# Optimization experiments

Hardware: AMD Instinct MI355X
Metric: run time of the kernel (lower is better)

## Reference

```python
import math
import jax, jax.numpy as jnp
from jax import lax
import numpy as np

D_MODEL = 2048
BATCH = 8
SEQ = 2048
DEPTH = 2
DEC_BATCH = 8
DEC_SEQ = 4096

HEAD_DIM = 128
GRID_W = 64
Q_BLOCK = 128
EPS = 1e-6
NEG_INF = -1e30

A_HEADS = D_MODEL // (4 * HEAD_DIM)
B_HEADS = D_MODEL // (2 * HEAD_DIM)
NA_KH_MAX = 8
NA_KW = 16
C_PATTERNS = ((128, 1), (512, 4), (2048, 16))
C_HEADS_PER_GROUP = D_MODEL // (4 * HEAD_DIM)
C_HEADS = len(C_PATTERNS) * C_HEADS_PER_GROUP
D_HEADS = 3 * D_MODEL // (4 * HEAD_DIM)
D_KV_HEADS = D_HEADS // 3
ROPE_THETA = 10000.0
ROPE_ROW_DIMS = HEAD_DIM // 2
ROPE_COL_DIMS = HEAD_DIM - ROPE_ROW_DIMS
FFN_HIDDEN = ((8 * D_MODEL + 3 * 256 - 1) // (3 * 256)) * 256

A_W = A_HEADS * 2 * HEAD_DIM
B_W = B_HEADS * HEAD_DIM
EV_IN = 3 * A_W + 3 * B_W
EV_OUT = A_W + B_W
C_W = C_HEADS * HEAD_DIM
DQ_W = D_HEADS * HEAD_DIM
DKV_W = D_KV_HEADS * HEAD_DIM
OD_IN = 3 * C_W + DQ_W + 2 * DKV_W
OD_OUT = C_HEADS_PER_GROUP * HEAD_DIM + DQ_W
N_EVEN = (DEPTH + 1) // 2
N_ODD = DEPTH // 2


def rms_norm(x, g):
    xf = x.astype(jnp.float32)
    y = xf * lax.rsqrt(jnp.mean(xf * xf, axis=-1, keepdims=True) + EPS)
    return (y * g.astype(jnp.float32)).astype(x.dtype)


def alibi_slopes(n):
    return jnp.asarray([2.0 ** (-8.0 * (i + 1) / n) for i in range(n)], dtype=jnp.float32)


def lambda_init_fn(layer_idx):
    return 0.8 - 0.6 * math.exp(-0.3 * layer_idx)


def diff_attention(q, k, v, lam, slopes):
    B, H, S, _, hd = q.shape
    nblk = S // Q_BLOCK
    scale = hd ** -0.5
    kpos = jnp.arange(S)
    qblocks = q.reshape(B, H, nblk, Q_BLOCK, 2, hd).transpose(2, 0, 1, 3, 4, 5)

    def block(args):
        qi, bi = args
        s = jnp.einsum("bhqcd,bhkcd->bhcqk", qi, k, preferred_element_type=jnp.float32) * scale
        qpos = bi * Q_BLOCK + jnp.arange(Q_BLOCK)
        dist = jnp.abs(qpos[:, None] - kpos[None, :]).astype(jnp.float32)
        s = s - (slopes[:, None, None] * dist)[None, :, None]
        p = jax.nn.softmax(s, axis=-1)
        a = p[:, :, 0] - lam * p[:, :, 1]
        return jnp.einsum("bhqk,bhkd->bhqd", a.astype(v.dtype), v)

    o = lax.map(block, (qblocks, jnp.arange(nblk)))
    return o.transpose(1, 2, 0, 3, 4).reshape(B, H, S, 2 * hd)


def neighbourhood_attention(q, k, v, rpb):
    B, H, S, hd = q.shape
    rows = S // GRID_W
    kh = min(NA_KH_MAX, rows)
    scale = hd ** -0.5
    qg = q.reshape(B, H, rows, GRID_W, hd)
    kg = k.reshape(B, H, rows, GRID_W, hd)
    vg = v.reshape(B, H, rows, GRID_W, hd)
    c = jnp.arange(GRID_W)
    c0 = jnp.clip(c - NA_KW // 2, 0, GRID_W - NA_KW)
    col_mask = (c[None, :] >= c0[:, None]) & (c[None, :] < c0[:, None] + NA_KW)
    dc = jnp.clip(c[None, :] - c[:, None], 1 - NA_KW, NA_KW - 1) + NA_KW - 1
    rpb_cols = jnp.take(rpb, dc, axis=2)

    def row_block(r):
        r0 = jnp.clip(r - kh // 2, 0, rows - kh)
        qr = lax.dynamic_index_in_dim(qg, r, axis=2, keepdims=False)
        kr = lax.dynamic_slice_in_dim(kg, r0, kh, axis=2)
        vr = lax.dynamic_slice_in_dim(vg, r0, kh, axis=2)
        s = jnp.einsum("bhqd,bhiwd->bhqiw", qr, kr, preferred_element_type=jnp.float32) * scale
        dr = r0 + jnp.arange(kh) - r + NA_KH_MAX - 1
        bias = jnp.take(rpb_cols, dr, axis=1).transpose(0, 2, 1, 3)
        s = jnp.where(col_mask[:, None, :], s + bias[None], NEG_INF)
        p = jax.nn.softmax(s.reshape(B, H, GRID_W, kh * GRID_W), axis=-1).reshape(s.shape)
        return jnp.einsum("bhqiw,bhiwd->bhqd", p.astype(v.dtype), vr)

    o = lax.map(row_block, jnp.arange(rows))
    return o.transpose(1, 2, 0, 3, 4).reshape(B, H, S, hd)


def dilated_group(q, k, v, dil, radius, slopes):
    B, H, S, hd = q.shape
    L = S // dil
    scale = hd ** -0.5

    def split(a):
        return a.reshape(B, H, L, dil, hd).transpose(0, 1, 3, 2, 4)

    qs, ks, vs = split(q), split(k), split(v)
    qb = min(Q_BLOCK, L)
    nblk = -(-L // qb)
    Lp = nblk * qb
    qs = jnp.pad(qs, ((0, 0), (0, 0), (0, 0), (0, Lp - L), (0, 0)))
    kpad = ((0, 0), (0, 0), (0, 0), (radius, radius + Lp - L), (0, 0))
    kp, vp = jnp.pad(ks, kpad), jnp.pad(vs, kpad)
    band = jnp.arange(nblk)[:, None] * qb + jnp.arange(qb + 2 * radius)[None, :]
    kb = jnp.take(kp, band, axis=3)
    vb = jnp.take(vp, band, axis=3)
    qbk = qs.reshape(B, H, dil, nblk, qb, hd)
    s = jnp.einsum("bhrnqd,bhrnkd->bhrnqk", qbk, kb, preferred_element_type=jnp.float32) * scale
    qm = jnp.arange(nblk)[:, None] * qb + jnp.arange(qb)[None, :]
    km = band - radius
    rel = km[:, None, :] - qm[:, :, None]
    valid = (jnp.abs(rel) <= radius) & (km[:, None, :] >= 0) & (km[:, None, :] < L)
    dist = (dil * jnp.abs(rel)).astype(jnp.float32)
    bias = -slopes[:, None, None, None] * dist
    s = jnp.where(valid, s + bias[None, :, None], NEG_INF)
    lse = jax.nn.logsumexp(s, axis=-1)
    p = jnp.exp(s - lse[..., None])
    o = jnp.einsum("bhrnqk,bhrnkd->bhrnqd", p.astype(v.dtype), vb)
    o = o.reshape(B, H, dil, Lp, hd)[:, :, :, :L].transpose(0, 1, 3, 2, 4).reshape(B, H, S, hd)
    lse = lse.reshape(B, H, dil, Lp)[:, :, :, :L].transpose(0, 1, 3, 2).reshape(B, H, S)
    return o, lse


def axial_rope(S):
    t = jnp.arange(S)
    row = (t // GRID_W).astype(jnp.float32)
    col = (t % GRID_W).astype(jnp.float32)
    f_row = ROPE_THETA ** (-jnp.arange(0, ROPE_ROW_DIMS, 2, dtype=jnp.float32) / ROPE_ROW_DIMS)
    f_col = ROPE_THETA ** (-jnp.arange(0, ROPE_COL_DIMS, 2, dtype=jnp.float32) / ROPE_COL_DIMS)
    ang = jnp.concatenate([row[:, None] * f_row[None, :], col[:, None] * f_col[None, :]], axis=-1)
    return jnp.cos(ang), jnp.sin(ang)


def apply_rope(x, cos, sin):
    xf = x.astype(jnp.float32).reshape(x.shape[:-1] + (x.shape[-1] // 2, 2))
    x0, x1 = xf[..., 0], xf[..., 1]
    y = jnp.stack([x0 * cos - x1 * sin, x0 * sin + x1 * cos], axis=-1)
    return y.reshape(x.shape).astype(x.dtype)


def gqa_attention(q, k, v):
    B, Hq, S, hd = q.shape
    Hkv = k.shape[1]
    G = Hq // Hkv
    nblk = S // Q_BLOCK
    scale = hd ** -0.5
    qblocks = q.reshape(B, Hkv, G, nblk, Q_BLOCK, hd).transpose(3, 0, 1, 2, 4, 5)

    def block(qi):
        s = jnp.einsum("bkgqd,bksd->bkgqs", qi, k, preferred_element_type=jnp.float32) * scale
        p = jax.nn.softmax(s, axis=-1)
        return jnp.einsum("bkgqs,bksd->bkgqd", p.astype(v.dtype), v)

    o = lax.map(block, qblocks)
    return o.transpose(1, 2, 3, 0, 4, 5).reshape(B, Hq, S, hd)


def heads(a, n):
    B, S, _ = a.shape
    return a.reshape(B, S, n, -1).transpose(0, 2, 1, 3)


def even_mixer(h, w_in, lam_vec, subln_g, rpb, w_out, lambda_init):
    B, S, _ = h.shape
    proj = h @ w_in
    cuts = np.cumsum([A_W, A_W, A_W, B_W, B_W]).tolist()
    qa, ka, va, qn, kn, vn = jnp.split(proj, cuts, axis=-1)
    qa = qa.reshape(B, S, A_HEADS, 2, HEAD_DIM).transpose(0, 2, 1, 3, 4)
    ka = ka.reshape(B, S, A_HEADS, 2, HEAD_DIM).transpose(0, 2, 1, 3, 4)
    va = heads(va, A_HEADS)
    lv = lam_vec.astype(jnp.float32)
    lam = jnp.exp(jnp.sum(lv[0] * lv[1])) - jnp.exp(jnp.sum(lv[2] * lv[3])) + lambda_init
    oa = diff_attention(qa, ka, va, lam, alibi_slopes(A_HEADS))
    oa = rms_norm(oa, subln_g) * (1.0 - lambda_init)
    oa = oa.transpose(0, 2, 1, 3).reshape(B, S, A_W)
    ob = neighbourhood_attention(heads(qn, B_HEADS), heads(kn, B_HEADS), heads(vn, B_HEADS), rpb)
    ob = ob.transpose(0, 2, 1, 3).reshape(B, S, B_W)
    return jnp.concatenate([oa, ob], axis=-1) @ w_out


def odd_mixer(h, w_in, qk_norm_g, w_out):
    B, S, _ = h.shape
    proj = h @ w_in
    cuts = np.cumsum([C_W, C_W, C_W, DQ_W, DKV_W]).tolist()
    qc, kc, vc, qd, kd, vd = jnp.split(proj, cuts, axis=-1)
    ng = len(C_PATTERNS)
    qc = qc.reshape(B, S, ng, C_HEADS_PER_GROUP, HEAD_DIM)
    kc = kc.reshape(B, S, ng, C_HEADS_PER_GROUP, HEAD_DIM)
    vc = vc.reshape(B, S, ng, C_HEADS_PER_GROUP, HEAD_DIM)
    slopes = alibi_slopes(C_HEADS).reshape(ng, C_HEADS_PER_GROUP)
    outs, lses = [], []
    for g, (win, dil) in enumerate(C_PATTERNS):
        o, l = dilated_group(qc[:, :, g].transpose(0, 2, 1, 3), kc[:, :, g].transpose(0, 2, 1, 3),
                             vc[:, :, g].transpose(0, 2, 1, 3), dil, win // (2 * dil), slopes[g])
        outs.append(o)
        lses.append(l)
    alpha = jax.nn.softmax(jnp.stack(lses, axis=0), axis=0)
    oc = jnp.sum(alpha[..., None] * jnp.stack(outs, axis=0).astype(jnp.float32), axis=0).astype(h.dtype)
    oc = oc.transpose(0, 2, 1, 3).reshape(B, S, C_HEADS_PER_GROUP * HEAD_DIM)
    cos, sin = axial_rope(S)
    qd = apply_rope(rms_norm(heads(qd, D_HEADS), qk_norm_g[0]), cos, sin)
    kd = apply_rope(rms_norm(heads(kd, D_KV_HEADS), qk_norm_g[1]), cos, sin)
    od = gqa_attention(qd, kd, heads(vd, D_KV_HEADS))
    od = od.transpose(0, 2, 1, 3).reshape(B, S, DQ_W)
    return jnp.concatenate([oc, od], axis=-1) @ w_out


def swiglu(h, w_gate, w_up, w_down):
    return (jax.nn.silu(h @ w_gate) * (h @ w_up)) @ w_down


def trunk(x, attn_norm_g, ev_w_in, ev_lambda, ev_subln_g, ev_rpb, ev_w_out,
          od_w_in, od_qk_norm_g, od_w_out, ffn_norm_g, ffn_w_gate, ffn_w_up, ffn_w_down,
          final_norm_g):
    h = x
    for i in range(DEPTH):
        hn = rms_norm(h, attn_norm_g[i])
        j = i // 2
        if i % 2 == 0:
            h = h + even_mixer(hn, ev_w_in[j], ev_lambda[j], ev_subln_g[j], ev_rpb[j],
                               ev_w_out[j], lambda_init_fn(i))
        else:
            h = h + odd_mixer(hn, od_w_in[j], od_qk_norm_g[j], od_w_out[j])
        h = h + swiglu(rms_norm(h, ffn_norm_g[i]), ffn_w_gate[i], ffn_w_up[i], ffn_w_down[i])
    return rms_norm(h, final_norm_g)


def setup_inputs(seed: int = 0) -> dict:
    key = jax.random.key(seed)
    ks = jax.random.split(key, 17)
    f32 = jnp.float32

    def nrm(k, shape, scale):
        return jax.random.normal(k, shape, f32) * scale

    D = D_MODEL
    return {
        "x_prompt": nrm(ks[0], (BATCH, SEQ, D), 1.0),
        "x_sample": nrm(ks[1], (DEC_BATCH, DEC_SEQ, D), 1.0),
# ... rest of the reference not shown
```

## Files before the change

kernel.hip:

```cpp
#include <hip/hip_runtime.h>
#include <hip/hip_cooperative_groups.h>
#include <cstdio>
#include <cstdint>
namespace cg = cooperative_groups;

typedef unsigned short bf16_t;
typedef short bf16x8 __attribute__((ext_vector_type(8)));
typedef short s16x4 __attribute__((ext_vector_type(4)));
typedef float f32x4 __attribute__((ext_vector_type(4)));
typedef float f32x16 __attribute__((ext_vector_type(16)));
typedef unsigned u32x4 __attribute__((ext_vector_type(4)));
typedef unsigned u32x2 __attribute__((ext_vector_type(2)));

constexpr int DM = 2048, FF = 5632, TCMAX = 32768, NCHUNK = 2;
constexpr int EVN = 6144, ODN = 7168;
constexpr float EPS = 1e-6f;
constexpr int NTHREADS = 512;

constexpr size_t SZ_WINE = (size_t)EVN * DM * 2, SZ_WOUT = (size_t)DM * DM * 2, SZ_WINO = (size_t)ODN * DM * 2;
constexpr size_t SZ_WGU = (size_t)2 * FF * DM * 2, SZ_WD = (size_t)DM * FF * 2;
constexpr size_t OFF_WINE = 0;
constexpr size_t OFF_WOUTE = OFF_WINE + SZ_WINE;
constexpr size_t OFF_WINO = OFF_WOUTE + SZ_WOUT;
constexpr size_t OFF_WOUTO = OFF_WINO + SZ_WINO;
// ... 285 lines not shown
    if (!has_next) break;
#pragma unroll
    for (int a = 0; a < 2; ++a)
#pragma unroll
      for (int b = 0; b < 2; ++b)
#pragma unroll
        for (int m = 0; m < 4; ++m)
#pragma unroll
          for (int n = 0; n < 2; ++n) acc[a][b][m][n] = (f32x4){0.f, 0.f, 0.f, 0.f};
    cpm = npm; cpn = npn; cA = nA; cB = nB; ++ui;
    if (wr == 1) PG8_BAR;
  }
  PG8_WAIT_V(0);
  PG8_BAR;
#undef PG8_SA
#undef PG8_SB
#undef PG8_STAGE
#undef PG8_LDA
#undef PG8_LDB
#undef PG8_MMA
#undef PG8_WAIT_V
#undef PG8_WAIT_L
#undef PG8_BAR
#undef PG8_SCHED
}

constexpr float SCALE = 0.088388347648318440f;
constexpr float THR = 8.f;
constexpr float M_INIT = -30000.f, MASKV = -1.0e9f;
constexpr int KVBLK = 64;
constexpr size_t SHM_V = KVBLK * 128 * 2, SHM_K = KVBLK * 128 * 2;
constexpr size_t ATT_TBL_OFF = 2 * SHM_V + 2 * SHM_K + 8 * 64 * 4;
#define KSWZ(row, colB) ((row) * 256 + ((colB) ^ (((row) & 7) << 4)))
#define SBAR() __builtin_amdgcn_sched_barrier(0)
__device__ __forceinline__ int crow(int r, int hi) { return (r & 3) + 8 * (r >> 2) + 4 * hi; }

__device__ __forceinline__ void partialSM(f32x16& p0, f32x16& p1, float& m_reg, float& mn, float& alpha) {
  constexpr float C = SCALE * 1.4426950408889634f;
  float pmax = p0[0];
#pragma unroll
  for (int r = 1; r < 16; ++r) pmax = fmaxf(pmax, p0[r]);
#pragma unroll
  for (int r = 0; r < 16; ++r) pmax = fmaxf(pmax, p1[r]);
  { auto rr = __builtin_amdgcn_permlane32_swap(__float_as_uint(pmax), __float_as_uint(pmax), false, false);
    pmax = fmaxf(__uint_as_float(rr[0]), __uint_as_float(rr[1])); }
  if (__builtin_expect(__all(pmax - m_reg <= THR / SCALE), 1)) { mn = m_reg; alpha = 1.f; }
  else { mn = fmaxf(m_reg, pmax); alpha = __builtin_amdgcn_exp2f((m_reg - mn) * C); m_reg = mn; }
  const float mnC = -mn * C;
#pragma unroll
  for (int r = 0; r < 16; ++r) p0[r] = fmaf(p0[r], C, mnC);
#pragma unroll
  for (int r = 0; r < 16; ++r) p1[r] = fmaf(p1[r], C, mnC);
#pragma unroll
  for (int r = 0; r < 16; ++r) p0[r] = __builtin_amdgcn_exp2f(p0[r]);
}
__device__ __forceinline__ void finishSM(f32x16& p0, f32x16& p1, float alpha, float& l_reg, bf16x8& pa0, bf16x8& pa1, bf16x8& pa2, bf16x8& pa3) {
#pragma unroll
  for (int r = 0; r < 16; ++r) p1[r] = __builtin_amdgcn_exp2f(p1[r]);
  float ps = 0;
#pragma unroll
  for (int r = 0; r < 16; ++r) ps += p0[r];
#pragma unroll
  for (int r = 0; r < 16; ++r) ps += p1[r];
  { auto rr = __builtin_amdgcn_permlane32_swap(__float_as_uint(ps), __float_as_uint(ps), false, false);
    ps = __uint_as_float(rr[0]) + __uint_as_float(rr[1]); }
  l_reg = l_reg * alpha + ps;
#define PK4(P, BASE, OUT) do { unsigned a0 = cvtpk(P[BASE + 0], P[BASE + 1]), a1 = cvtpk(P[BASE + 2], P[BASE + 3]);   \
    unsigned b0 = cvtpk(P[BASE + 4], P[BASE + 5]), b1 = cvtpk(P[BASE + 6], P[BASE + 7]);                              \
    auto r0 = __builtin_amdgcn_permlane32_swap(a0, b0, false, false); auto r1 = __builtin_amdgcn_permlane32_swap(a1, b1, false, false); \
    u32x4 w = {r0[0], r1[0], r0[1], r1[1]}; OUT = *reinterpret_cast<bf16x8*>(&w); } while (0)
  PK4(p0, 0, pa0); PK4(p0, 8, pa1); PK4(p1, 0, pa2); PK4(p1, 8, pa3);
#undef PK4
}
__device__ __forceinline__ bool partialSM_z(f32x16& p0, f32x16& p1, float& m_reg, float& mn, float& alpha) {
  constexpr float C = SCALE * 1.4426950408889634f;
  float pmax = p0[0];
#pragma unroll
  for (int r = 1; r < 16; ++r) pmax = fmaxf(pmax, p0[r]);
#pragma unroll
  for (int r = 0; r < 16; ++r) pmax = fmaxf(pmax, p1[r]);
  { auto rr = __builtin_amdgcn_permlane32_swap(__float_as_uint(pmax), __float_as_uint(pmax), false, false);
    pmax = fmaxf(__uint_as_float(rr[0]), __uint_as_float(rr[1])); }
  const bool allz = __all(pmax - m_reg < -140.f / C);
  if (__builtin_expect(__all(pmax - m_reg <= THR / SCALE), 1)) { mn = m_reg; alpha = 1.f; }
  else { mn = fmaxf(m_reg, pmax); alpha = __builtin_amdgcn_exp2f((m_reg - mn) * C); m_reg = mn; }
  const float mnC = -mn * C;
#pragma unroll
  for (int r = 0; r < 16; ++r) p0[r] = fmaf(p0[r], C, mnC);
#pragma unroll
  for (int r = 0; r < 16; ++r) p1[r] = fmaf(p1[r], C, mnC);
#pragma unroll
  for (int r = 0; r < 16; ++r) p0[r] = __builtin_amdgcn_exp2f(p0[r]);
  return allz;
}
__device__ __forceinline__ void partialSM_fix(f32x16& p0, f32x16& p1, const float m_reg) {
  constexpr float C = SCALE * 1.4426950408889634f;
  const float mnC = -m_reg * C;
#pragma unroll
  for (int r = 0; r < 16; ++r) p0[r] = fmaf(p0[r], C, mnC);
#pragma unroll
  for (int r = 0; r < 16; ++r) p1[r] = fmaf(p1[r], C, mnC);
#pragma unroll
  for (int r = 0; r < 16; ++r) p0[r] = __builtin_amdgcn_exp2f(p0[r]);
}
__device__ __forceinline__ void finishSM_fix(f32x16& p0, f32x16& p1, bf16x8& pa0, bf16x8& pa1, bf16x8& pa2, bf16x8& pa3) {
#pragma unroll
  for (int r = 0; r < 16; ++r) p1[r] = __builtin_amdgcn_exp2f(p1[r]);
#define PK4(P, BASE, OUT) do { unsigned a0 = cvtpk(P[BASE + 0], P[BASE + 1]), a1 = cvtpk(P[BASE + 2], P[BASE + 3]);   \
    unsigned b0 = cvtpk(P[BASE + 4], P[BASE + 5]), b1 = cvtpk(P[BASE + 6], P[BASE + 7]);                              \
    auto r0 = __builtin_amdgcn_permlane32_swap(a0, b0, false, false); auto r1 = __builtin_amdgcn_permlane32_swap(a1, b1, false, false); \
    u32x4 w = {r0[0], r1[0], r0[1], r1[1]}; OUT = *reinterpret_cast<bf16x8*>(&w); } while (0)
  PK4(p0, 0, pa0); PK4(p0, 8, pa1); PK4(p1, 0, pa2); PK4(p1, 8, pa3);
#undef PK4
}
__device__ __forceinline__ void qkt(f32x16& p0, f32x16& p1, const bf16_t* Ks, const bf16x8* qr, int r32, int hi) {
  p0 = f32x16{}; p1 = f32x16{};
#pragma unroll
  for (int d0 = 0; d0 < 8; ++d0) { const int cb = (d0 * 16 + hi * 8) * 2;
    const bf16x8 b0 = *reinterpret_cast<const bf16x8*>((const char*)Ks + KSWZ(r32, cb));
    const bf16x8 b1 = *reinterpret_cast<const bf16x8*>((const char*)Ks + KSWZ(32 + r32, cb));
    p0 = __builtin_amdgcn_mfma_f32_32x32x16_bf16(b0, qr[d0], p0, 0, 0, 0);
    p1 = __builtin_amdgcn_mfma_f32_32x32x16_bf16(b1, qr[d0], p1, 0, 0, 0); }
}
__device__ __forceinline__ int v_st(int k, int c) { const int kk = (k & ~0xC) | ((k & 4) << 1) | ((k & 8) >> 1); return ((kk >> 3) * 4 + (c >> 5)) * 512 + ((kk & 7) * 32 + (c & 31)) * 2; }
__device__ __forceinline__ int v_rd_base(int lane) { return ((lane & 3) << 3) | (((lane >> 2) & 3) << 6) | (((lane >> 4) & 1) << 5) | (((lane >> 5) & 1) << 8); }
constexpr int v_rd_off(int d0, int ks, int half) { return d0 * 512 + ks * 4096 + half * 2048; }
template <int OFF> __device__ __forceinline__ s16x4 tr_read(int vb) {
  s16x4 r; asm volatile("ds_read_b64_tr_b16 %0, %1 offset:%2" : "=&v"(r) : "v"(vb), "i"(OFF) : "memory"); return r;
}
template <int D0> __device__ __forceinline__ void pv_one(f32x16& od, int vb, bf16x8 pa0, bf16x8 pa1, bf16x8 pa2, bf16x8 pa3) {
  const s16x4 l0 = tr_read<v_rd_off(D0, 0, 0)>(vb), h0 = tr_read<v_rd_off(D0, 0, 1)>(vb), l1 = tr_read<v_rd_off(D0, 1, 0)>(vb), h1 = tr_read<v_rd_off(D0, 1, 1)>(vb);
  const s16x4 l2 = tr_read<v_rd_off(D0, 2, 0)>(vb), h2 = tr_read<v_rd_off(D0, 2, 1)>(vb), l3 = tr_read<v_rd_off(D0, 3, 0)>(vb), h3 = tr_read<v_rd_off(D0, 3, 1)>(vb);
  asm volatile("s_waitcnt lgkmcnt(0)" ::: "memory"); SBAR();
#define PK(L, H) (bf16x8){L[0], L[1], L[2], L[3], H[0], H[1], H[2], H[3]}
  od = __builtin_amdgcn_mfma_f32_32x32x16_bf16(pa0, PK(l0, h0), od, 0, 0, 0);
  od = __builtin_amdgcn_mfma_f32_32x32x16_bf16(pa1, PK(l1, h1), od, 0, 0, 0);
  od = __builtin_amdgcn_mfma_f32_32x32x16_bf16(pa2, PK(l2, h2), od, 0, 0, 0);
  od = __builtin_amdgcn_mfma_f32_32x32x16_bf16(pa3, PK(l3, h3), od, 0, 0, 0);
#undef PK
}
__device__ __forceinline__ void pv_d0(f32x16* o, int vb, bf16x8 pa0, bf16x8 pa1, bf16x8 pa2, bf16x8 pa3) {
  pv_one<0>(o[0], vb, pa0, pa1, pa2, pa3); pv_one<1>(o[1], vb, pa0, pa1, pa2, pa3); pv_one<2>(o[2], vb, pa0, pa1, pa2, pa3); pv_one<3>(o[3], vb, pa0, pa1, pa2, pa3);
}

struct AttnArgs {
  const bf16_t* Q; const bf16_t* K; const bf16_t* V; bf16_t* O; float* lse;
  int ldq, ldk, ldo, ldl;
  int q0, kt0, nt;
  int lL, ldil;
  float nsl;
  int rows;
  const float* qg = nullptr;
};

template <int MODE>
__device__ __forceinline__ void apply_bias(f32x16& p0, f32x16& p1, const int kt, const int rho_q, const int hi, const float nsl, const int lL,
                                           const float* tbl, const int qrow_g, const int qc, const int r0, const int c0) {
  if constexpr (MODE == 1 || MODE == 2) {
    const float fd = (float)(kt - rho_q + 4 * hi);
    bool tile_ok = true;
    if constexpr (MODE == 2) tile_ok = ((kt >> lL) == (rho_q >> lL));
#pragma unroll
    for (int r = 0; r < 16; ++r) {
      const float c = (float)((r & 3) + 8 * (r >> 2));
      const float d0 = fabsf(fd + c), d1 = fabsf(fd + (c + 32.f));
      float v0 = fmaf(nsl, d0, p0[r]), v1 = fmaf(nsl, d1, p1[r]);
// ... 9 lines not shown
    for (int r = 0; r < 16; ++r) {
      const int cc = (r & 3) + 8 * (r >> 2);
      const float b0 = trow[cc], b1 = trow[cc + 32];
      p0[r] = (mlo & (1u << cc)) ? p0[r] + b0 : MASKV; p1[r] = (mhi & (1u << cc)) ? p1[r] + b1 : MASKV;
    }
  }
}

template <int MODE, int FIX = 0>
__device__ __forceinline__ void attn_body(const AttnArgs a, char* lds, float& m_io, float& l_io, unsigned long long& zmask) {
  const int tid = otid(), wid = __builtin_amdgcn_readfirstlane(tid >> 6), lane = tid & 63, r32 = lane & 31, hi = lane >> 5;
  bf16_t* V_lds = (bf16_t*)lds; bf16_t* K_lds = (bf16_t*)(lds + 2 * SHM_V);
  float* wsl = (float*)(lds + 2 * SHM_V + 2 * SHM_K) + wid * 64; float* li_l = wsl; float* al_l = wsl + 32;
  const float* tbl = (const float*)(lds + ATT_TBL_OFF);
  float m_reg = FIX ? m_io : M_INIT, l_reg = FIX ? l_io : 0.f; f32x16 o[4] = {}; bf16x8 qr[8];
  const int Lm = (1 << a.lL) - 1, lL = a.lL, ldil = a.ldil;
#define TOK(rho) ((((rho) & Lm) << ldil) + ((rho) >> lL))
  const int rho_q = a.q0 + wid * 32 + r32;
  const bf16_t* Qw = a.Q + (long)TOK(rho_q) * a.ldq + hi * 8;
#pragma unroll
  for (int d0 = 0; d0 < 8; ++d0) qr[d0] = *reinterpret_cast<const bf16x8*>(Qw + d0 * 16);
  if constexpr (MODE == 0) {
    float ssq = 0.f;
#pragma unroll
    for (int d0 = 0; d0 < 8; ++d0) { const u32x4 w = *reinterpret_cast<const u32x4*>(&qr[d0]);
#pragma unroll
      for (int k = 0; k < 4; ++k) { const float x0 = bflo(w[k]), x1 = bfhi(w[k]); ssq += x0 * x0 + x1 * x1; } }
    { auto rr = __builtin_amdgcn_permlane32_swap(__float_as_uint(ssq), __float_as_uint(ssq), false, false);
      ssq = __uint_as_float(rr[0]) + __uint_as_float(rr[1]); }
    const float rs = rsqrtf(ssq * (1.f / 128.f) + EPS);
    const int pos = rho_q & (a.rows - 1);
    const float prow = (float)(pos >> 6), pcol = (float)(pos & 63);
#pragma unroll
    for (int d0 = 0; d0 < 8; ++d0) {
      const float pp = (d0 < 4) ? prow : pcol;
      u32x4 w = *reinterpret_cast<const u32x4*>(&qr[d0]);
      const float* gp = a.qg + d0 * 16 + hi * 8;
      const f32x4 g0 = *(const f32x4*)gp, g1 = *(const f32x4*)(gp + 4);
      const float gg[8] = {g0[0], g0[1], g0[2], g0[3], g1[0], g1[1], g1[2], g1[3]};
#pragma unroll
      for (int k = 0; k < 4; ++k) {
        const float fr = exp2f(-(float)((d0 & 3) * 8 + hi * 4 + k) * (13.287712379549449f / 32.f)) * 0.15915494309189535f;
        const float rev = pp * fr;
        const float sn = __builtin_amdgcn_sinf(rev), cs = __builtin_amdgcn_cosf(rev);
        const float x0 = bflo(w[k]) * rs * gg[2 * k], x1 = bfhi(w[k]) * rs * gg[2 * k + 1];
        w[k] = cvtpk(x0 * cs - x1 * sn, x0 * sn + x1 * cs);
      }
      qr[d0] = *reinterpret_cast<bf16x8*>(&w);
    }
  }
  int qrow_g = 0, qc = 0, r0 = 0, c0 = 0, lLb = lL;
  if constexpr (MODE == 3) {
    const int qrg = (a.q0 + wid * 32) >> 6, qcol = ((wid & 1) << 5) + r32;
    r0 = min(max(qrg - 4, 0), a.rows - 8);
    const int cw = min(max(qcol - 8, 0), 48);
    const unsigned long long cm = (0xffffull << cw) >> (4 * hi);
    qc = (int)(unsigned)cm; c0 = (int)(unsigned)(cm >> 32);
    qrow_g = 63 - qcol + 4 * hi; lLb = qrg;
  }
  const float nsl = a.nsl;
  const int sr = tid >> 4, sc = (tid & 15) * 8, vst0 = v_st(sr, sc), vst1 = v_st(32 + sr, sc);
  const int vb0 = (int)(uintptr_t)V_lds + v_rd_base(lane);
  const char* Kp = (const char*)a.K; const char* Vp = (const char*)a.V; const int ldk = a.ldk;
  bf16x8 vs0, vs1, ks0, ks1;
#define SLOAD(k0) do { const unsigned t0_ = (unsigned)(TOK((k0) + sr) * ldk + sc) * 2u, t1_ = (unsigned)(TOK((k0) + 32 + sr) * ldk + sc) * 2u; \
    vs0 = *reinterpret_cast<const bf16x8*>(Vp + t0_); vs1 = *reinterpret_cast<const bf16x8*>(Vp + t1_); \
    ks0 = *reinterpret_cast<const bf16x8*>(Kp + t0_); ks1 = *reinterpret_cast<const bf16x8*>(Kp + t1_); } while (0)
#define SWRITE(b, V0, V1, K0, K1) do { *(bf16x8*)((char*)V_lds + (b) * SHM_V + vst0) = V0; \
    *(bf16x8*)((char*)V_lds + (b) * SHM_V + vst1) = V1; const int kc_ = sc * 2; \
    *(bf16x8*)((char*)K_lds + (b) * SHM_K + KSWZ(sr, kc_)) = K0; \
    *(bf16x8*)((char*)K_lds + (b) * SHM_K + KSWZ(32 + sr, kc_)) = K1; } while (0)
#define SWAIT() asm volatile("s_waitcnt vmcnt(0)" ::: "memory")
#define RESC(al) do { if (__any((al) < 1.f)) { if (hi == 0) al_l[r32] = (al); asm volatile("s_waitcnt lgkmcnt(0)" ::: "memory"); \
    for (int d = 0; d < 4; ++d) for (int r = 0; r < 16; ++r) o[d][r] *= al_l[crow(r, hi)]; } } while (0)
#define BIAS(P0, P1, kt) apply_bias<MODE>(P0, P1, (kt), rho_q, hi, nsl, lLb, tbl, qrow_g, qc, r0, c0)
#define PSM(P0, P1, MN, AL) do { if constexpr (FIX) { partialSM_fix(P0, P1, m_reg); AL = 1.f; } else partialSM(P0, P1, m_reg, MN, AL); } while (0)
#define FSM(P0, P1, AL) do { if constexpr (FIX) finishSM_fix(P0, P1, pa0, pa1, pa2, pa3); else finishSM(P0, P1, AL, l_reg, pa0, pa1, pa2, pa3); } while (0)
#define RESCX(AL) do { if constexpr (!FIX) RESC(AL); } while (0)
  f32x16 pA0, pA1, pB0, pB1; float mnA, mnB, alA, alB; bf16x8 pa0, pa1, pa2, pa3; const int NT = a.nt; const int kt0 = a.kt0;
  const int qw_u = __builtin_amdgcn_readfirstlane(a.q0 + wid * 32), r0_u = __builtin_amdgcn_readfirstlane(r0);
  const int d0t = a.q0 >> 6;
#define KT(j) ((MODE == 1 && !FIX) ? 64 * ((j) < 4 ? d0t + (j) : ((j) - 4 < d0t ? (j) - 4 : (j))) : kt0 + (j) * KVBLK)
#define ACT(j, kt) ((MODE == 0) ? true : (MODE == 1) ? true : (MODE == 2) ? ((((kt) >> lL) == (qw_u >> lL)) && ((kt) <= qw_u + 95) && ((kt) + 127 >= qw_u)) : ((((kt) >> 6) >= r0_u) && (((kt) >> 6) < r0_u + 8)))
#define PSMZ(P0, P1, MN, AL, ACTV, J) do { if constexpr (MODE == 1 && !FIX) { if (partialSM_z(P0, P1, m_reg, MN, AL)) zmask |= 1ull << ((J) >> 6); } else PSM(P0, P1, MN, AL); } while (0)
  if constexpr (MODE == 1 && !FIX) zmask = 0ull;
  bool actA, actB;
  { const int k_ = KT(0); SLOAD(k_); } SWAIT(); SWRITE(0, vs0, vs1, ks0, ks1); __syncthreads();
  { const int k_ = KT(0); actA = ACT(0, k_);
    if (actA) { qkt(pA0, pA1, K_lds, qr, r32, hi); BIAS(pA0, pA1, k_); PSMZ(pA0, pA1, mnA, alA, actA, k_); } else alA = 1.f; }
  { const int k_ = KT(1); SLOAD(k_); }
  SWAIT(); SWRITE(1, vs0, vs1, ks0, ks1); __syncthreads();
  for (int j = 1; j + 1 < NT; j += 2) {
    const int kj = KT(j), kj1 = KT(j + 1), kj2 = KT(j + 2);
    actB = ACT(j, kj);
    SBAR(); if (actB) qkt(pB0, pB1, (bf16_t*)((char*)K_lds + SHM_K), qr, r32, hi);
    if (actA) FSM(pA0, pA1, alA); SBAR();
    SLOAD(kj1); SBAR();
    if (actA) pv_d0(o, vb0, pa0, pa1, pa2, pa3);
    if (actB) { BIAS(pB0, pB1, kj); PSMZ(pB0, pB1, mnB, alB, actB, kj); } else alB = 1.f;
    __syncthreads(); SWAIT(); SWRITE(0, vs0, vs1, ks0, ks1);
    RESCX(alB); __syncthreads();
    actA = ACT(j + 1, kj1);
    SBAR(); if (actA) qkt(pA0, pA1, K_lds, qr, r32, hi);
    if (actB) FSM(pB0, pB1, alB); SBAR();
    SLOAD(kj2); SBAR();
    if (actB) pv_d0(o, vb0 + (int)SHM_V, pa0, pa1, pa2, pa3);
    if (actA) { BIAS(pA0, pA1, kj1); PSMZ(pA0, pA1, mnA, alA, actA, kj1); } else alA = 1.f;
    __syncthreads(); SWAIT(); SWRITE(1, vs0, vs1, ks0, ks1);
    RESCX(alA); __syncthreads();
  }
  { const int kl = KT(NT - 1);
    actB = ACT(NT - 1, kl);
    SBAR(); if (actB) qkt(pB0, pB1, (bf16_t*)((char*)K_lds + SHM_K), qr, r32, hi);
    if (actA) FSM(pA0, pA1, alA); SBAR();
    if (actA) pv_d0(o, vb0, pa0, pa1, pa2, pa3);
    if (actB) { BIAS(pB0, pB1, kl); PSMZ(pB0, pB1, mnB, alB, actB, kl); } else alB = 1.f; }
  __syncthreads(); RESCX(alB);
  if (actB) { FSM(pB0, pB1, alB); SBAR();
    pv_d0(o, vb0 + (int)SHM_V, pa0, pa1, pa2, pa3); }
#undef KT
#undef PSMZ
#undef ACT
  if (hi == 0) li_l[r32] = l_reg; asm volatile("s_waitcnt lgkmcnt(0)" ::: "memory");
#pragma unroll
  for (int r = 0; r < 16; ++r) {
    const int orow = crow(r, hi); const float rli = __builtin_amdgcn_rcpf(li_l[orow]);
    bf16_t* Ow = a.O + (long)TOK(a.q0 + wid * 32 + orow) * a.ldo + r32;
#pragma unroll
    for (int d0 = 0; d0 < 4; ++d0) Ow[d0 * 32] = (bf16_t)(cvtpk(o[d0][r] * rli, 0.f) & 0xffffu);
  }
  if (a.lse != nullptr && hi == 0) a.lse[(long)TOK(rho_q) * a.ldl] = m_reg * SCALE + __logf(l_reg);
  if constexpr (!FIX) { m_io = m_reg; l_io = l_reg; }
  if constexpr (MODE == 1 && !FIX) {
    asm volatile("" ::: "memory");
    if (lane == 0) { ((unsigned*)wsl)[0] = (unsigned)zmask; ((unsigned*)wsl)[1] = (unsigned)(zmask >> 32); }
  }
  __syncthreads();
  if constexpr (MODE == 1 && !FIX) {
    unsigned zl = ~0u, zh = ~0u;
#pragma unroll
    for (int w = 0; w < 8; ++w) { const unsigned* q = (const unsigned*)((const float*)(lds + 2 * SHM_V + 2 * SHM_K) + w * 64); zl &= q[0]; zh &= q[1]; }
    zmask = ((unsigned long long)(unsigned)__builtin_amdgcn_readfirstlane((int)zh) << 32) | (unsigned)__builtin_amdgcn_readfirstlane((int)zl);
  }
#undef TOK
#undef SLOAD
#undef SWRITE
#undef SWAIT
#undef RESC
#undef BIAS
#undef PSM
#undef FSM
#undef RESCX
}

__device__ __forceinline__ int xcd_remap(int L, int n) { return (L & 7) * (n >> 3) + (L >> 3); }

__device__ __forceinline__ void attn_even(const Params& p, int S, int lS, int tc, int ci, char* lds) {
  char* ws = p.ws; const bf16_t* proj = (const bf16_t*)(ws + OFF_PROJ); bf16_t* tmp = (bf16_t*)(ws + OFF_TMP); bf16_t* ao = (bf16_t*)(ws + OFF_AO);
  bf16_t* tmp2 = (bf16_t*)(ws + OFF_PROJ) + (size_t)tc * EVN;
  const int nseq = tc / S, nqb = S / 256, lq = lS - 8;
  const int n1 = nseq * 4 * nqb;
  const int wid_ = otid() >> 6, lane_ = otid() & 63;
  const float* lv = p.ev_lambda;
  float s1 = lv[lane_] * lv[128 + lane_] + lv[64 + lane_] * lv[192 + lane_];
  float s2 = lv[256 + lane_] * lv[384 + lane_] + lv[320 + lane_] * lv[448 + lane_];
  s1 = wave_sum(s1); s2 = wave_sum(s2);
  const float lam = __expf(s1) - __expf(s2) + 0.2f;
// ... 90 lines not shown
    a.Q = base + g * 512 + j * 128; a.K = base + 1536 + g * 512 + j * 128; a.V = base + 3072 + g * 512 + j * 128;
    a.O = base + g * 512 + j * 128; a.lse = lseb + (size_t)g * tc * 4 + (size_t)b * S * 4 + j;
    a.ldq = ODN; a.ldk = ODN; a.ldo = ODN; a.ldl = 4; a.q0 = q0; a.kt0 = k0; a.nt = (k1 - k0) >> 6; a.ldil = 2 * g; a.lL = lS - 2 * g;
    a.nsl = -exp2f(-8.f * (float)(gj + 1) / 12.f) * (float)(1 << (2 * g)) / SCALE; a.rows = 0;
    { float ms_, ls_; unsigned long long zm_ = 0ull; attn_body<2>(a, lds, ms_, ls_, zm_); }
  }
}

__device__ __forceinline__ void combine_diff(const Params& p, int tc) {
  char* ws = p.ws; const bf16_t* t1 = (const bf16_t*)(ws + OFF_TMP); const bf16_t* t2 = (const bf16_t*)(ws + OFF_PROJ) + (size_t)tc * EVN; bf16_t* ao = (bf16_t*)(ws + OFF_AO);
  const int tid_ = otid(); const int lane = tid_ & 63; const int gw = obid() * 8 + (tid_ >> 6), nw = gridDim.x * 8;
  const float* lv = p.ev_lambda;
  float s1 = lv[lane] * lv[128 + lane] + lv[64 + lane] * lv[192 + lane];
  float s2 = lv[256 + lane] * lv[384 + lane] + lv[320 + lane] * lv[448 + lane];
  s1 = wave_sum(s1); s2 = wave_sum(s2);
  const float lam = __expf(s1) - __expf(s2) + 0.2f;
  const f32x4 g4 = *(const f32x4*)(p.ev_subln_g + lane * 4);
  for (int tok = gw; tok < tc; tok += nw) {
    u32x2 a[4], b[4];
#pragma unroll
    for (int h = 0; h < 4; ++h) { const size_t off = (size_t)tok * 1024 + h * 256 + lane * 4; a[h] = *(const u32x2*)(t1 + off); b[h] = *(const u32x2*)(t2 + off); }
#pragma unroll
    for (int h = 0; h < 4; ++h) {
      const float o0 = bflo(a[h][0]) - lam * bflo(b[h][0]), o1 = bfhi(a[h][0]) - lam * bfhi(b[h][0]), o2 = bflo(a[h][1]) - lam * bflo(b[h][1]), o3 = bfhi(a[h][1]) - lam * bfhi(b[h][1]);
      float ss = o0 * o0 + o1 * o1 + o2 * o2 + o3 * o3; ss = wave_sum(ss);
      const float rs = rsqrtf(ss * (1.f / 256.f) + EPS) * 0.8f;
      const u32x2 wv = {cvtpk(o0 * rs * g4[0], o1 * rs * g4[1]), cvtpk(o2 * rs * g4[2], o3 * rs * g4[3])};
      *(u32x2*)(ao + (size_t)tok * DM + h * 256 + lane * 4) = wv;
    }
  }
}
__device__ __forceinline__ void combine_dil(const Params& p, int tc) {
  char* ws = p.ws; const bf16_t* proj = (const bf16_t*)(ws + OFF_PROJ); const float* lseb = (const float*)(ws + OFF_LSE); bf16_t* ao = (bf16_t*)(ws + OFF_AO);
  const int tid_ = otid(); const int lane = tid_ & 63; const int gw = obid() * 8 + (tid_ >> 6), nw = gridDim.x * 8;
  const int j = lane >> 4;
  for (int tok = gw; tok < tc; tok += nw) {
    const float l0 = lseb[(size_t)tok * 4 + j], l1 = lseb[(size_t)tc * 4 + (size_t)tok * 4 + j], l2 = lseb[(size_t)2 * tc * 4 + (size_t)tok * 4 + j];
    const float mx = fmaxf(l0, fmaxf(l1, l2)); const float e0 = __expf(l0 - mx), e1 = __expf(l1 - mx), e2 = __expf(l2 - mx);
    const float inv = 1.f / (e0 + e1 + e2); const float a0 = e0 * inv, a1 = e1 * inv, a2 = e2 * inv;
    const size_t off = (size_t)tok * ODN + lane * 8;
    const u32x4 x0 = *(const u32x4*)(proj + off), x1 = *(const u32x4*)(proj + off + 512), x2 = *(const u32x4*)(proj + off + 1024);
    u32x4 w;
#pragma unroll
    for (int i = 0; i < 4; ++i) {
      const float lo = a0 * bflo(x0[i]) + a1 * bflo(x1[i]) + a2 * bflo(x2[i]);
      const float hi = a0 * bfhi(x0[i]) + a1 * bfhi(x1[i]) + a2 * bfhi(x2[i]);
      w[i] = cvtpk(lo, hi);
    }
    *(u32x4*)(ao + (size_t)tok * DM + lane * 8) = w;
  }
}
__device__ __forceinline__ void rope_pass(const Params& p, int S, int tc) {
  bf16_t* proj = (bf16_t*)(p.ws + OFF_PROJ);
  const int tid_ = otid(); const int lane = tid_ & 63; const int gw = obid() * 8 + (tid_ >> 6), nw = gridDim.x * 8;
  const float gk0 = p.od_qk_norm_g[128 + 2 * lane], gk1 = p.od_qk_norm_g[128 + 2 * lane + 1];
  const float freq = exp2f(-(float)(lane & 31) * (13.287712379549449f / 32.f)) * 0.15915494309189535f;
  for (int tok = gw; tok < tc; tok += 2 * nw) {
    const int tok2 = (tok + nw < tc) ? tok + nw : tok;
    unsigned* ptr = (unsigned*)(proj + (size_t)tok * ODN + 6144) + lane;
    unsigned* ptr2 = (unsigned*)(proj + (size_t)tok2 * ODN + 6144) + lane;
    unsigned x[4], y[4];
#pragma unroll
    for (int hh = 0; hh < 4; ++hh) { x[hh] = ptr[hh * 64]; y[hh] = ptr2[hh * 64]; }
#pragma unroll
    for (int t = 0; t < 2; ++t) {
      const int pos = (t == 0 ? tok : tok2) & (S - 1);
      const float pp = (float)((lane < 32) ? (pos >> 6) : (pos & 63));
      const float rev = pp * freq;
      const float sn = __builtin_amdgcn_sinf(rev), cs = __builtin_amdgcn_cosf(rev);
      if (t == 1 && tok2 == tok) break;
#pragma unroll
      for (int hh = 0; hh < 4; ++hh) {
        const unsigned xv = (t == 0) ? x[hh] : y[hh];
        const float x0 = bflo(xv), x1 = bfhi(xv);
        float ss = x0 * x0 + x1 * x1; ss = wave_sum(ss);
        const float rs = rsqrtf(ss * (1.f / 128.f) + EPS);
        const float y0 = x0 * rs * gk0, y1 = x1 * rs * gk1;
        (t == 0 ? ptr : ptr2)[hh * 64] = cvtpk(y0 * cs - y1 * sn, y0 * sn + y1 * cs);
      }
    }
  }
}

__device__ __forceinline__ void rope_k_local(const Params& p, int S, int tc) {
  bf16_t* proj = (bf16_t*)(p.ws + OFF_PROJ);
  const int tid_ = otid(); const int lane = tid_ & 63, wv = tid_ >> 6;
  const float gk0 = p.od_qk_norm_g[128 + 2 * lane], gk1 = p.od_qk_norm_g[128 + 2 * lane + 1];
  const float freq = exp2f(-(float)(lane & 31) * (13.287712379549449f / 32.f)) * 0.15915494309189535f;
  const int nM = tc / BM, nN = ODN / BM;
  int pm, pn;
  for (int i = 0; gemm_next(i, nM, nN, pm, pn); ++i) {
    if (pn != 24 && pn != 25) continue;
    for (int t0 = wv * 64; t0 < wv * 64 + 64; t0 += 4) {
      unsigned x[4]; unsigned* ptr[4]; int posv[4];
#pragma unroll
      for (int k = 0; k < 4; ++k) {
        const int t = t0 + k, row = t >> 1, hd = t & 1; const int tok = pm * BM + row;
        ptr[k] = (unsigned*)(proj + (size_t)tok * ODN + pn * BM + hd * 128) + lane; posv[k] = tok & (S - 1);
        x[k] = *ptr[k];
      }
#pragma unroll
      for (int k = 0; k < 4; ++k) {
        const float pp = (float)((lane < 32) ? (posv[k] >> 6) : (posv[k] & 63));
        const float rev = pp * freq;
        const float sn = __builtin_amdgcn_sinf(rev), cs = __builtin_amdgcn_cosf(rev);
        const float x0 = bflo(x[k]), x1 = bfhi(x[k]);
        float ss = x0 * x0 + x1 * x1; ss = wave_sum(ss);
        const float rs = rsqrtf(ss * (1.f / 128.f) + EPS);
        const float y0 = x0 * rs * gk0, y1 = x1 * rs * gk1;
        *ptr[k] = cvtpk(y0 * cs - y1 * sn, y0 * sn + y1 * cs);
      }
    }
  }
}

#define XB_TMO      128
#define XB_XCNT(j)  (256  + 64 * (j))
#define XB_XSUB(j)  (1280 + 64 * (j))
#define XB_XGEN(j)  (2304 + 64 * (j))
#define XB_TOP      3328
#define XB_TOPGEN   3392
#define XB_SPIN_CAP (1u << 22)
__device__ __forceinline__ unsigned xb_ld(unsigned* p)              { return __hip_atomic_load(p, __ATOMIC_RELAXED, __HIP_MEMORY_SCOPE_AGENT); }
__device__ __forceinline__ unsigned xb_add(unsigned* p, unsigned v) { return __hip_atomic_fetch_add(p, v, __ATOMIC_RELAXED, __HIP_MEMORY_SCOPE_AGENT); }
__device__ __forceinline__ unsigned xb_xcc_id() { return (unsigned)__builtin_amdgcn_s_getreg((3 << 11) | 20) & 0xFu; }
#define XB_SPIN(cond, bar) do { unsigned _sp = 0; while (cond) { __builtin_amdgcn_s_sleep(1); \
    if ((++_sp & 255u) == 0u) { if (xb_ld(&(bar)[XB_TMO])) break; if (_sp > XB_SPIN_CAP) { atomicAdd(&(bar)[XB_TMO], 1u); break; } } } } while (0)
struct XcdBarrier { unsigned* bar; unsigned x; volatile LAS unsigned* st; };
__device__ __forceinline__ XcdBarrier xcd_barrier_post(unsigned* bar, volatile LAS unsigned* st) {
  XcdBarrier b; b.bar = bar; b.x = xb_xcc_id(); b.st = st;
  if (threadIdx.x == 0) (void)xb_add(&bar[XB_XCNT(b.x)], 1u);
  return b;
}
__device__ __forceinline__ void xcd_barrier_complete(unsigned* bar, unsigned x, unsigned& nloc, unsigned& nx) {
  const unsigned G = gridDim.x * gridDim.y * gridDim.z;
  unsigned sum, cnt, mine, sp = 0u;
  for (;;) {
    sum = 0u; cnt = 0u; mine = 0u;
#pragma unroll
    for (unsigned j = 0; j < 16; ++j) { const unsigned c = xb_ld(&bar[XB_XCNT(j)]); sum += c; cnt += (c > 0u) ? 1u : 0u; mine = (j == x) ? c : mine; }
    if (sum == G) break;
    __builtin_amdgcn_s_sleep(1);
    if ((++sp & 255u) == 0u) { if (xb_ld(&bar[XB_TMO])) break; if (sp > XB_SPIN_CAP) { atomicAdd(&bar[XB_TMO], 1u); break; } }
  }
  nloc = mine > 0u ? mine : 1u; nx = cnt > 0u ? cnt : 1u;
}
__device__ __forceinline__ void xcd_barrier(const XcdBarrier& b) {
  asm volatile("s_waitcnt vmcnt(0)" ::: "memory");
  __syncthreads();
  if (threadIdx.x == 0) {
    unsigned* bar = b.bar;
    __builtin_amdgcn_s_waitcnt(0);
    unsigned nloc = b.st[0], nx = b.st[1];
    if (nloc == 0u) { xcd_barrier_complete(bar, b.x, nloc, nx); b.st[0] = nloc; b.st[1] = nx; }
    const unsigned old = xb_add(&bar[XB_XSUB(b.x)], 1u);
    const unsigned gen = old / nloc;
    if (old + 1u == (gen + 1u) * nloc) {
      __builtin_amdgcn_fence(__ATOMIC_RELEASE, "agent");
      asm volatile("s_waitcnt vmcnt(0)" ::: "memory");
      const unsigned og = xb_add(&bar[XB_TOP], 1u);
      const unsigned tg = og / nx;
      if (og + 1u == (tg + 1u) * nx) xb_add(&bar[XB_TOPGEN], 1u);
      else XB_SPIN(xb_ld(&bar[XB_TOPGEN]) == tg, bar);
      __builtin_amdgcn_fence(__ATOMIC_ACQUIRE, "agent");
      xb_add(&bar[XB_XGEN(b.x)], 1u);
      asm volatile("s_waitcnt vmcnt(0)" ::: "memory");
    } else {
      XB_SPIN(xb_ld(&bar[XB_XGEN(b.x)]) == gen, bar);
      __builtin_amdgcn_fence(__ATOMIC_ACQUIRE, "agent");
      asm volatile("s_waitcnt vmcnt(0)" ::: "memory");
    }
  }
  __syncthreads();
}

constexpr int LDS_BYTES = GEMM_LDS + 16;

__global__ void __launch_bounds__(NTHREADS) mega_fwd(Params p) {
  extern __shared__ __attribute__((aligned(16))) char smem[];
  cg::grid_group grid = cg::this_grid();
  char* ws = p.ws;
  bf16_t* xn = (bf16_t*)(ws + OFF_XN); bf16_t* proj = (bf16_t*)(ws + OFF_PROJ); bf16_t* ao = (bf16_t*)(ws + OFF_AO);
  LAS unsigned char* shm = (LAS unsigned char*)smem;

  volatile LAS unsigned* bst = (volatile LAS unsigned*)((LAS unsigned char*)smem + GEMM_LDS);
  if (threadIdx.x == 0) { bst[0] = 0u; bst[1] = 0u; }
  __syncthreads();
  const XcdBarrier xbar = xcd_barrier_post((unsigned*)(ws + OFF_BAR), bst);
  convert_weights(p, (float*)smem);

  constexpr int NPH = 8;
  float* ssq_all = (float*)(ws + OFF_SSQ);
#pragma unroll 1
  for (int step = 0; step < NCHUNK * 2 * NPH; ++step) {
    const int ci = step / (2 * NPH), rem = step - ci * (2 * NPH), layer = rem / NPH, ph = rem - layer * NPH;
    const int S = (ci == 0) ? 2048 : 4096, lS = (ci == 0) ? 11 : 12;
    const int TC = (ci == 0) ? 16384 : 32768;
    const float* xin = (ci == 0) ? p.x_prompt : p.x_sample;
    float* h = p.out + (size_t)ci * 16384 * DM;
    float* ssq_c = ssq_all + (size_t)ci * 5 * TCMAX;
    bool did = true;
    switch (ph) {
      case 0:
        if (layer == 0) cast_rows(xin, xn, ssq_c, TC); else did = false;
        break;
      case 1: {
        EpiArgs e; e.outb = proj; e.ldc = (layer == 0) ? EVN : ODN; e.res = nullptr; e.outf = nullptr; e.ssq_in = ssq_c + (size_t)(2 * layer) * TCMAX; e.ssq_out = nullptr;
        gemm_phase<0>(xn, (const bf16_t*)(ws + (layer == 0 ? OFF_WINE : OFF_WINO)), TC, (layer == 0) ? EVN : ODN, DM, shm, e);
        if (layer == 1) rope_k_local(p, S, TC);
      } break;
      case 2:
        did = false;
        break;
      case 3:
        if (layer == 0) attn_even(p, S, lS, TC, ci, smem); else attn_odd(p, S, lS, TC, smem);
        break;
      case 4:
        if (layer == 1) combine_dil(p, TC); else did = false;
        break;
      case 5: {
        EpiArgs e; e.outb = xn; e.ldc = 0; e.res = xn; e.outf = nullptr; e.ssq_in = nullptr; e.ssq_out = ssq_c + (size_t)(2 * layer + 1) * TCMAX;
        gemm_phase<1>(ao, (const bf16_t*)(ws + (layer == 0 ? OFF_WOUTE : OFF_WOUTO)), TC, DM, DM, shm, e);
      } break;
      case 6: {
        EpiArgs e; e.outb = proj; e.ldc = FF; e.res = nullptr; e.outf = nullptr; e.ssq_in = ssq_c + (size_t)(2 * layer + 1) * TCMAX; e.ssq_out = nullptr;
        gemm_phase<2>(xn, (const bf16_t*)(ws + OFF_WGU + (size_t)layer * SZ_WGU), TC, 2 * FF, DM, shm, e);
      } break;
      default: {
        EpiArgs e; e.outb = xn; e.ldc = 0; e.res = xn; e.outf = nullptr; e.ssq_in = nullptr; e.ssq_out = ssq_c + (size_t)(2 * layer + 2) * TCMAX;
        gemm_phase<1>(proj, (const bf16_t*)(ws + OFF_WD + (size_t)layer * SZ_WD), TC, DM, FF, shm, e);
      } break;
    }
    if (step == 0) grid.sync();
    else if (did) xcd_barrier(xbar);
    if (ph == NPH - 1 && layer == 1) {
      final_norm_rows(xn, p.final_norm_g, h, TC);
      xcd_barrier(xbar);
    }
  }
}

extern "C" void kernel_launch(void* const* d_in, const int* in_sizes, int n_in, void* d_out, int out_size, void* d_ws, size_t ws_size, hipStream_t stream) {
  static int grid_blocks = 0;
  if (!grid_blocks) {
    if (ws_size < WS_END) { fprintf(stderr, "kernel_launch: workspace too small: %zu < %zu\n", ws_size, (size_t)WS_END); return; }
    if (hipFuncSetAttribute((const void*)mega_fwd, hipFuncAttributeMaxDynamicSharedMemorySize, LDS_BYTES) != hipSuccess) { fprintf(stderr, "hipFuncSetAttribute failed\n"); return; }
    int dev = 0, cus = 0, per_cu = 0;
    hipGetDevice(&dev);
    hipDeviceGetAttribute(&cus, hipDeviceAttributeMultiprocessorCount, dev);
    if (hipOccupancyMaxActiveBlocksPerMultiprocessor(&per_cu, (const void*)mega_fwd, NTHREADS, LDS_BYTES) != hipSuccess || per_cu < 1) { fprintf(stderr, "occupancy query failed\n"); return; }
    int g = cus * per_cu; if (g > 256) g = 256; g &= ~7;
    grid_blocks = g;
  }
  Params p{};
  p.x_prompt = (const float*)d_in[0]; p.x_sample = (const float*)d_in[1]; p.attn_norm_g = (const float*)d_in[2]; p.ev_w_in = (const float*)d_in[3];
  p.ev_lambda = (const float*)d_in[4]; p.ev_subln_g = (const float*)d_in[5]; p.ev_rpb = (const float*)d_in[6]; p.ev_w_out = (const float*)d_in[7];
  p.od_w_in = (const float*)d_in[8]; p.od_qk_norm_g = (const float*)d_in[9]; p.od_w_out = (const float*)d_in[10]; p.ffn_norm_g = (const float*)d_in[11];
  p.ffn_w_gate = (const float*)d_in[12]; p.ffn_w_up = (const float*)d_in[13]; p.ffn_w_down = (const float*)d_in[14]; p.final_norm_g = (const float*)d_in[15];
  p.out = (float*)d_out; p.ws = (char*)d_ws;
  if (hipMemsetAsync((char*)d_ws + OFF_BAR, 0, ZERO_BYTES, stream) != hipSuccess) { fprintf(stderr, "memset failed\n"); return; }
  void* args[] = {&p};
  hipError_t e = hipLaunchCooperativeKernel((const void*)mega_fwd, dim3(grid_blocks), dim3(NTHREADS), args, LDS_BYTES, stream);
  if (e != hipSuccess) fprintf(stderr, "cooperative launch failed: %s (grid %d)\n", hipGetErrorString(e), grid_blocks);
}
```

Baseline: 11.95 ms.

## Skip fully-masked attention tiles and move K RoPE to separate phase

```diff
diff --git a/kernel.hip b/kernel.hip
--- a/kernel.hip
+++ b/kernel.hip
@@ -391,6 +391,7 @@
   { auto rr = __builtin_amdgcn_permlane32_swap(__float_as_uint(pmax), __float_as_uint(pmax), false, false);
     pmax = fmaxf(__uint_as_float(rr[0]), __uint_as_float(rr[1])); }
   const bool allz = __all(pmax - m_reg < -140.f / C);
+  if (allz) { alpha = 1.f; return true; }
   if (__builtin_expect(__all(pmax - m_reg <= THR / SCALE), 1)) { mn = m_reg; alpha = 1.f; }
   else { mn = fmaxf(m_reg, pmax); alpha = __builtin_amdgcn_exp2f((m_reg - mn) * C); m_reg = mn; }
   const float mnC = -mn * C;
@@ -566,7 +567,7 @@
   const int d0t = a.q0 >> 6;
 #define KT(j) ((MODE == 1 && !FIX) ? 64 * ((j) < 4 ? d0t + (j) : ((j) - 4 < d0t ? (j) - 4 : (j))) : kt0 + (j) * KVBLK)
 #define ACT(j, kt) ((MODE == 0) ? true : (MODE == 1) ? true : (MODE == 2) ? ((((kt) >> lL) == (qw_u >> lL)) && ((kt) <= qw_u + 95) && ((kt) + 127 >= qw_u)) : ((((kt) >> 6) >= r0_u) && (((kt) >> 6) < r0_u + 8)))
-#define PSMZ(P0, P1, MN, AL, ACTV, J) do { if constexpr (MODE == 1 && !FIX) { if (partialSM_z(P0, P1, m_reg, MN, AL)) zmask |= 1ull << ((J) >> 6); } else PSM(P0, P1, MN, AL); } while (0)
+#define PSMZ(P0, P1, MN, AL, ACTV, J) do { if constexpr (MODE == 1 && !FIX) { if (partialSM_z(P0, P1, m_reg, MN, AL)) { zmask |= 1ull << ((J) >> 6); ACTV = false; } }     else PSM(P0, P1, MN, AL); } while (0)
   if constexpr (MODE == 1 && !FIX) zmask = 0ull;
   bool actA, actB;
   { const int k_ = KT(0); SLOAD(k_); } SWAIT(); SWRITE(0, vs0, vs1, ks0, ks1); __syncthreads();
@@ -823,38 +824,6 @@
   }
 }
 
-__device__ __forceinline__ void rope_k_local(const Params& p, int S, int tc) {
-  bf16_t* proj = (bf16_t*)(p.ws + OFF_PROJ);
-  const int tid_ = otid(); const int lane = tid_ & 63, wv = tid_ >> 6;
-  const float gk0 = p.od_qk_norm_g[128 + 2 * lane], gk1 = p.od_qk_norm_g[128 + 2 * lane + 1];
-  const float freq = exp2f(-(float)(lane & 31) * (13.287712379549449f / 32.f)) * 0.15915494309189535f;
-  const int nM = tc / BM, nN = ODN / BM;
-  int pm, pn;
-  for (int i = 0; gemm_next(i, nM, nN, pm, pn); ++i) {
-    if (pn != 24 && pn != 25) continue;
-    for (int t0 = wv * 64; t0 < wv * 64 + 64; t0 += 4) {
-      unsigned x[4]; unsigned* ptr[4]; int posv[4];
-#pragma unroll
-      for (int k = 0; k < 4; ++k) {
-        const int t = t0 + k, row = t >> 1, hd = t & 1; const int tok = pm * BM + row;
-        ptr[k] = (unsigned*)(proj + (size_t)tok * ODN + pn * BM + hd * 128) + lane; posv[k] = tok & (S - 1);
-        x[k] = *ptr[k];
-      }
-#pragma unroll
-      for (int k = 0; k < 4; ++k) {
-        const float pp = (float)((lane < 32) ? (posv[k] >> 6) : (posv[k] & 63));
-        const float rev = pp * freq;
-        const float sn = __builtin_amdgcn_sinf(rev), cs = __builtin_amdgcn_cosf(rev);
-        const float x0 = bflo(x[k]), x1 = bfhi(x[k]);
-        float ss = x0 * x0 + x1 * x1; ss = wave_sum(ss);
-        const float rs = rsqrtf(ss * (1.f / 128.f) + EPS);
-        const float y0 = x0 * rs * gk0, y1 = x1 * rs * gk1;
-        *ptr[k] = cvtpk(y0 * cs - y1 * sn, y0 * sn + y1 * cs);
-      }
-    }
-  }
-}
-
 #define XB_TMO      128
 #define XB_XCNT(j)  (256  + 64 * (j))
 #define XB_XSUB(j)  (1280 + 64 * (j))
@@ -948,10 +917,9 @@
       case 1: {
         EpiArgs e; e.outb = proj; e.ldc = (layer == 0) ? EVN : ODN; e.res = nullptr; e.outf = nullptr; e.ssq_in = ssq_c + (size_t)(2 * layer) * TCMAX; e.ssq_out = nullptr;
         gemm_phase<0>(xn, (const bf16_t*)(ws + (layer == 0 ? OFF_WINE : OFF_WINO)), TC, (layer == 0) ? EVN : ODN, DM, shm, e);
-        if (layer == 1) rope_k_local(p, S, TC);
       } break;
       case 2:
-        did = false;
+        if (layer == 1) rope_pass(p, S, TC); else did = false;
         break;
       case 3:
         if (layer == 0) attn_even(p, S, lS, TC, ci, smem); else attn_odd(p, S, lS, TC, smem);
```

Result: no change. 11.92 ms (-0.2%).
